# Kernel tuning notes

Measured on AMD Instinct MI355X. Metric: run time of the kernel, lower is better.

Reference implementation:

```python
import math
import jax, jax.numpy as jnp
from jax import lax
import numpy as np

D_MODEL = 1024
BATCH = 16
SEQ = 2048
DEPTH = 2

GRID_W = 64
CTX_LEN = 256
N_MIXERS = 4
GROUP_W = D_MODEL // N_MIXERS
D_MIX = N_MIXERS * GROUP_W
LN_EPS = 1e-5
CONF_K = 31
CONF_GROUPS = 4
NA_HEADS = 4
HEAD_DIM = GROUP_W // NA_HEADS
NA_KH = 8
NA_KW = 16
ROPE_BASE = 10000.0
HY_SHORT = 3
HY_BANDS = 16
HY_EMB = 1 + 2 * HY_BANDS
HY_HIDDEN = 64
HY_SIN_FREQ = 1.0
HY_MIN_DECAY = 3.0
HY_MAX_DECAY = 15.0
SSD_HEADS = 4
SSD_HEAD_DIM = GROUP_W // SSD_HEADS
SSD_GROUPS = 2
SSD_STATE = 64
SSD_CONV = 3
SSD_CHUNK = 128
XBC_W = GROUP_W + 2 * SSD_GROUPS * SSD_STATE
IN_COLS = 2 * GROUP_W + 3 * GROUP_W + 3 * GROUP_W + GROUP_W + XBC_W + 2 * SSD_HEADS
PEER_HEADS = 8
PEER_KEYS = 128
PEER_TOPK = 16
PEER_QDIM = 256
N_EXPERTS = PEER_KEYS * PEER_KEYS
PEER_BLOCK = 128


def _standardize(x):
    xf = x.astype(jnp.float32)
    mu = jnp.mean(xf, -1, keepdims=True)
    var = jnp.mean(jnp.square(xf - mu), -1, keepdims=True)
    return (xf - mu) * lax.rsqrt(var + LN_EPS)


def layer_norm(x, g, b):
    return (_standardize(x) * g + b).astype(x.dtype)


def dwconv(x, w):
    K, C = w.shape
    pad = (K - 1) // 2
    return lax.conv_general_dilated(x, w[:, None, :].astype(x.dtype), window_strides=(1,),
                                    padding=[(pad, pad)], dimension_numbers=('NWC', 'WIO', 'NWC'),
                                    feature_group_count=C)


def _split_cols(p):
    sizes = (2 * GROUP_W, 3 * GROUP_W, 3 * GROUP_W, GROUP_W, XBC_W, 2 * SSD_HEADS)
    points = [int(v) for v in np.cumsum(sizes)[:-1]]
    return jnp.split(p, points, axis=-1)


def conformer_conv(p, dw_w, dw_b, n_g, n_b):
    a, gate = jnp.split(p, 2, -1)
    u = a * jax.nn.sigmoid(gate)
    u = dwconv(u, dw_w) + dw_b
    Bsz, L, C = u.shape
    un = _standardize(u.reshape(Bsz, L, CONF_GROUPS, C // CONF_GROUPS)).reshape(Bsz, L, C)
    un = (un * n_g + n_b).astype(u.dtype)
    return jax.nn.silu(un)


def axial_rope(rows, head_dim):
    n_f = head_dim // 4
    inv = ROPE_BASE ** (-jnp.arange(n_f, dtype=jnp.float32) / n_f)
    t = jnp.arange(rows * GRID_W)
    r = (t // GRID_W).astype(jnp.float32)
    col = (t % GRID_W).astype(jnp.float32)
    ang = jnp.concatenate([r[:, None] * inv, col[:, None] * inv], -1)
    return jnp.cos(ang), jnp.sin(ang)


def apply_rope(x, cos, sin):
    x1, x2 = jnp.split(x.astype(jnp.float32), 2, -1)
    c = cos[None, :, None, :]
    s = sin[None, :, None, :]
    return jnp.concatenate([x1 * c - x2 * s, x1 * s + x2 * c], -1).astype(x.dtype)


def neighborhood_attention(q_rot, k_rot, v, q_plain, k_ctx, v_ctx, rpb):
    Bsz, S, H, d = q_rot.shape
    rows = S // GRID_W
    kh = min(NA_KH, rows)
    qg = q_rot.reshape(Bsz, rows, GRID_W, H, d)
    kg = k_rot.reshape(Bsz, rows, GRID_W, H, d)
    vg = v.reshape(Bsz, rows, GRID_W, H, d)
    qpg = q_plain.reshape(Bsz, rows, GRID_W, H, d)
    cq = jnp.arange(GRID_W)
    col_idx = jnp.clip(cq - NA_KW // 2, 0, GRID_W - NA_KW)[:, None] + jnp.arange(NA_KW)[None, :]
    col_bias_idx = col_idx - cq[:, None] + (NA_KW - 1)
    scale = d ** -0.5

    def row_block(r):
        rs = jnp.clip(r - kh // 2, 0, rows - kh)
        kr = lax.dynamic_slice_in_dim(kg, rs, kh, axis=1)[:, :, col_idx]
        vr = lax.dynamic_slice_in_dim(vg, rs, kh, axis=1)[:, :, col_idx]
        qr = lax.dynamic_index_in_dim(qg, r, axis=1, keepdims=False)
        qpr = lax.dynamic_index_in_dim(qpg, r, axis=1, keepdims=False)
        row_bias_idx = rs + jnp.arange(kh) - r + (NA_KH - 1)
        bias = rpb[:, row_bias_idx][:, :, col_bias_idx].transpose(0, 2, 1, 3)
        s_loc = jnp.einsum('bchd,bicjhd->bhcij', qr, kr).astype(jnp.float32) * scale + bias
        s_ctx = jnp.einsum('bchd,bnhd->bhcn', qpr, k_ctx).astype(jnp.float32) * scale
        logits = jnp.concatenate([s_loc.reshape(Bsz, H, GRID_W, kh * NA_KW), s_ctx], -1)
        p = jax.nn.softmax(logits, -1).astype(v.dtype)
        p_loc = p[..., :kh * NA_KW].reshape(Bsz, H, GRID_W, kh, NA_KW)
        p_ctx = p[..., kh * NA_KW:]
        return (jnp.einsum('bhcij,bicjhd->bchd', p_loc, vr)
                + jnp.einsum('bhcn,bnhd->bchd', p_ctx, v_ctx))

    out = lax.map(row_block, jnp.arange(rows))
    return out.transpose(1, 0, 2, 3, 4).reshape(Bsz, S, H * d)


def context_attention(q, k, v):
    s = jnp.einsum('bqhd,bkhd->bhqk', q, k).astype(jnp.float32) * (q.shape[-1] ** -0.5)
    p = jax.nn.softmax(s, -1).astype(v.dtype)
    return jnp.einsum('bhqk,bkhd->bqhd', p, v)


def hyena_filters(L, w1, b1, w2, b2, w3, decay):
    tn = jnp.arange(L, dtype=jnp.float32)[:, None] / L
    bands = jnp.arange(1, HY_BANDS + 1, dtype=jnp.float32)[None, :]
    ang = 2.0 * math.pi * bands * tn
    z = jnp.concatenate([tn, jnp.sin(ang), jnp.cos(ang)], -1)
    hmid = jnp.sin(HY_SIN_FREQ * (z @ w1.astype(jnp.float32) + b1.astype(jnp.float32)))
    hmid = jnp.sin(HY_SIN_FREQ * (hmid @ w2.astype(jnp.float32) + b2.astype(jnp.float32)))
    k = (hmid @ w3.astype(jnp.float32)) * jnp.exp(-tn * decay.astype(jnp.float32))
    k = k / (jnp.sum(jnp.abs(k), axis=0, keepdims=True) + 1e-6)
    return k[:, :GROUP_W], k[:, GROUP_W:]


def bidir_fftconv(u, k_fwd, k_bwd):
    L = u.shape[1]
    k2 = jnp.concatenate([k_fwd, jnp.zeros_like(k_fwd[:1]), k_bwd[1:][::-1]], 0)
    kf = jnp.fft.rfft(k2, n=2 * L, axis=0)
    uf = jnp.fft.rfft(u.astype(jnp.float32), n=2 * L, axis=1)
    return jnp.fft.irfft(uf * kf[None], n=2 * L, axis=1)[:, :L].astype(u.dtype)


def hyena(p, short_w, short_b, w1, b1, w2, b2, w3, decay, skip):
    L = p.shape[1]
    p = dwconv(p, short_w) + short_b
    x0, x1, v = jnp.split(p, 3, -1)
    k_fwd, k_bwd = hyena_filters(L, w1, b1, w2, b2, w3, decay)
    u = v * x1
    y = bidir_fftconv(u, k_fwd, k_bwd) + u * skip
    return y * x0


def segsum(a):
    T = a.shape[-1]
    a_rep = jnp.broadcast_to(a[..., None], a.shape + (T,))
    a_rep = jnp.where(jnp.tril(jnp.ones((T, T), bool), -1), a_rep, 0.0)
    s = jnp.cumsum(a_rep, axis=-2)
    return jnp.where(jnp.tril(jnp.ones((T, T), bool)), s, -jnp.inf)


def ssd_scan(x, dt, A, Bh, Ch, init_state, want_y):
    Bsz, L, H, P = x.shape
    N = Bh.shape[-1]
    nc = L // SSD_CHUNK
    xd = (x.astype(jnp.float32) * dt[..., None]).reshape(Bsz, nc, SSD_CHUNK, H, P)
    a = (dt * A).reshape(Bsz, nc, SSD_CHUNK, H).transpose(0, 3, 1, 2)
    Bc = Bh.astype(jnp.float32).reshape(Bsz, nc, SSD_CHUNK, H, N)
    Cc = Ch.astype(jnp.float32).reshape(Bsz, nc, SSD_CHUNK, H, N)
    a_cum = jnp.cumsum(a, -1)
    decay_states = jnp.exp(a_cum[..., -1:] - a_cum)
    states = jnp.einsum('bclhn,bhcl,bclhp->bchpn', Bc, decay_states, xd)
    states = jnp.concatenate([init_state[:, None], states], 1)
    decay_chunk = jnp.exp(segsum(jnp.pad(a_cum[..., -1], ((0, 0), (0, 0), (1, 0)))))
    new_states = jnp.einsum('bhzc,bchpn->bzhpn', decay_chunk, states)
    prev_states, final = new_states[:, :-1], new_states[:, -1]
    if not want_y:
        return None, final
    Lmat = jnp.exp(segsum(a))
    y_diag = jnp.einsum('bclhn,bcshn,bhcls,bcshp->bclhp', Cc, Bc, Lmat, xd)
    y_off = jnp.einsum('bclhn,bchpn,bhcl->bclhp', Cc, prev_states, jnp.exp(a_cum))
    return (y_diag + y_off).reshape(Bsz, L, H, P), final


def _flip(t):
    return jnp.flip(t, axis=1)


def ssd_bidir(z, xbc, dt_raw, init_f, init_b, want_y, conv_w, conv_b, a_log, dt_bias, d_skip, norm_g):
    Bsz, L, _ = xbc.shape
    xbc = jax.nn.silu(dwconv(xbc, conv_w) + conv_b)
    xs = xbc[..., :GROUP_W].reshape(Bsz, L, SSD_HEADS, SSD_HEAD_DIM)
    bc = xbc[..., GROUP_W:].reshape(Bsz, L, 2, SSD_GROUPS, SSD_STATE)
    rep = SSD_HEADS // SSD_GROUPS
    Bh = jnp.repeat(bc[:, :, 0], rep, axis=2)
    Ch = jnp.repeat(bc[:, :, 1], rep, axis=2)
    dt = jax.nn.softplus(dt_raw.astype(jnp.float32).reshape(Bsz, L, 2, SSD_HEADS) + dt_bias.astype(jnp.float32))
    A = -jnp.exp(a_log.astype(jnp.float32))
    y_f, s_f = ssd_scan(xs, dt[:, :, 0], A[0], Bh, Ch, init_f, want_y)
    y_b, s_b = ssd_scan(_flip(xs), _flip(dt[:, :, 1]), A[1], _flip(Bh), _flip(Ch), init_b, want_y)
    if not want_y:
        return None, s_f, s_b
    y = y_f + _flip(y_b) + xs.astype(jnp.float32) * d_skip.astype(jnp.float32)[:, None]
    yg = (y.reshape(Bsz, L, GROUP_W) * jax.nn.silu(z.astype(jnp.float32)))
    yg = yg.reshape(Bsz, L, SSD_GROUPS, GROUP_W // SSD_GROUPS)
    yg = yg * lax.rsqrt(jnp.mean(jnp.square(yg), -1, keepdims=True) + LN_EPS)
    return (yg.reshape(Bsz, L, GROUP_W) * norm_g).astype(z.dtype), s_f, s_b


def mixer_sublayer(h, hc, ctx_out, w_in, w_out, conf_dw_w, conf_dw_b, conf_norm_g, conf_norm_b, na_rpb,
                   hy_short_w, hy_short_b, hy_w1, hy_b1, hy_w2, hy_b2, hy_w3, hy_decay, hy_bias,
                   ssd_conv_w, ssd_conv_b, ssd_a_log, ssd_dt_bias, ssd_d, ssd_norm_g):
# ... rest of the reference not shown
```

## Files before the change

kernel.hip:

```cpp
#include <hip/hip_runtime.h>
#include <hip/hip_cooperative_groups.h>
#include <cstdio>
#include <cstdint>
namespace cg = cooperative_groups;

#ifndef MULTI_LAUNCH
#define MULTI_LAUNCH 0
#endif

typedef unsigned short bf16_t;
typedef __attribute__((ext_vector_type(8))) short bf16x8;
typedef __attribute__((ext_vector_type(4))) float f32x4;

#define D_MODEL 1024
#define NB 16
#define SEQ 2048
#define CTXL 256
#define NLAT 32768
#define NTOK 36864
#define PST 2816
#define NCH 36
#define LDS_BYTES 53248
#define NTHREADS 256
#define ALPHA 1.41421356237f
// ... 653 lines not shown
  if (lat) {
    const int hd = c & 63, i = hd & 31, hbase = c & ~63;
    const bool hi = hd >= 32;
    const int row = pos0 >> 6;
    const float* tc = P.ropetab; const float* ts = P.ropetab + 1024;
    for (int t = 0; t < 64; ++t) {
      const bf16_t* kr = P.Pbuf + (size_t)(tok0 + t) * PST + 768 + hbase;
      float x1 = bf2f(kr[i]), x2 = bf2f(kr[32 + i]);
      int pos = (i < 16) ? row : t;
      float cs = tc[pos * 16 + (i & 15)], sn = ts[pos * 16 + (i & 15)];
      float o = hi ? (x1 * sn + x2 * cs) : (x1 * cs - x2 * sn);
      P.krot[(size_t)(tok0 + t) * 256 + c] = f2bf(o);
    }
  }
  {
    float w[3][3], bsv[3];
#pragma unroll
    for (int q = 0; q < 3; ++q) {
      bsv[q] = P.hy_short_b[l * 768 + q * 256 + c];
#pragma unroll
      for (int k = 0; k < 3; ++k) w[q][k] = P.hy_short_w[(l * 3 + k) * 768 + q * 256 + c];
    }
    const size_t seqoff = lat ? ((size_t)b * 256 + c) * 2048 : (size_t)16 * 256 * 2048 + ((size_t)b * 256 + c) * 256;
    float pv[3], cu[3], nx[3];
#pragma unroll
    for (int q = 0; q < 3; ++q) {
      pv[q] = (pos0 > 0) ? bf2f(P.Pbuf[(size_t)(tok0 - 1) * PST + 1280 + q * 256 + c]) : 0.f;
      cu[q] = bf2f(P.Pbuf[(size_t)tok0 * PST + 1280 + q * 256 + c]);
    }
    for (int t8 = 0; t8 < 8; ++t8) {
      float uo[8], xo[8];
#pragma unroll
      for (int k = 0; k < 8; ++k) {
        int t = t8 * 8 + k;
        float r[3];
#pragma unroll
        for (int q = 0; q < 3; ++q) {
          nx[q] = (pos0 + t + 1 < len) ? bf2f(P.Pbuf[(size_t)(tok0 + t + 1) * PST + 1280 + q * 256 + c]) : 0.f;
          r[q] = w[q][0] * pv[q] + w[q][1] * cu[q] + w[q][2] * nx[q] + bsv[q];
          pv[q] = cu[q]; cu[q] = nx[q];
        }
        xo[k] = r[0]; uo[k] = r[2] * r[1];
      }
      *(uint4*)(P.uT + seqoff + pos0 + t8 * 8) = pack8(uo);
      *(uint4*)(P.x0T + seqoff + pos0 + t8 * 8) = pack8(xo);
    }
  }
}

__device__ __forceinline__ void hyfin_task(const Params& P, int l, bool lat, int b, int pos0) {
  const int c = tidx();
  const int tok0 = lat ? b * 2048 + pos0 : NLAT + b * 256 + pos0;
  const size_t seqoff = lat ? ((size_t)b * 256 + c) * 2048 : (size_t)16 * 256 * 2048 + ((size_t)b * 256 + c) * 256;
  const float skip = P.hy_bias[l * 256 + c];
  for (int t8 = 0; t8 < 8; ++t8) {
    float y[8], u[8], x0[8];
    unpack8(*(const uint4*)(P.yT + seqoff + pos0 + t8 * 8), y);
    unpack8(*(const uint4*)(P.uT + seqoff + pos0 + t8 * 8), u);
    unpack8(*(const uint4*)(P.x0T + seqoff + pos0 + t8 * 8), x0);
#pragma unroll
    for (int k = 0; k < 8; ++k)
      P.Ybuf[(size_t)(tok0 + t8 * 8 + k) * 1024 + 512 + c] = f2bf((y[k] + u[k] * skip) * x0[k]);
  }
}

__device__ __forceinline__ void hyconv_task(const Params& P, int l, bool lat, int c, int tb, unsigned char* smem) {
  const int L = lat ? 2048 : 256;
  unsigned* g = (unsigned*)smem;
  const int tid = tidx(), lane = tid & 63, wave = tid >> 6;
  __syncthreads();
  {
    const uint4* src = (const uint4*)gtab_ptr(P, l, lat ? 0 : 1, c);
    const int n16 = (4 * L * 2) / 16;
    for (int i = tid; i < n16; i += NTHREADS) ((uint4*)g)[i] = src[i];
  }
  __syncthreads();
  const int m = lane & 15, quad = lane >> 4;
  const size_t seqbase = lat ? 0 : (size_t)16 * 256 * 2048;
  const bf16_t* ub = P.uT + seqbase + ((size_t)m * 256 + c) * L + quad * 8;
  const int t0 = tb + wave * 64;
  f32x4 acc[4];
#pragma unroll
  for (int i = 0; i < 4; ++i) acc[i] = (f32x4){0.f, 0.f, 0.f, 0.f};
  for (int s0 = 0; s0 < L; s0 += 256) {
    bf16x8 ufr[8];
#pragma unroll
    for (int q = 0; q < 8; ++q) ufr[q] = *(const bf16x8*)(ub + s0 + q * 32);
#pragma unroll
    for (int q = 0; q < 8; ++q) {
#pragma unroll
      for (int i = 0; i < 4; ++i) {
        int o = (L - 1) + s0 + q * 32 - (t0 + i * 16) + quad * 8 - m;
        const unsigned* gp = g + (o & 1) * L + (o >> 1);
        uint4 tv = make_uint4(gp[0], gp[1], gp[2], gp[3]);
        acc[i] = mfma16(as_bf8(tv), ufr[q], acc[i]);
      }
    }
  }
  bf16_t* yb = P.yT + seqbase + ((size_t)m * 256 + c) * L;
#pragma unroll
  for (int i = 0; i < 4; ++i) {
    uint2 v; v.x = pack2(acc[i][0], acc[i][1]); v.y = pack2(acc[i][2], acc[i][3]);
    *(uint2*)(yb + t0 + i * 16 + quad * 4) = v;
  }
}

template <bool LOCAL>
__device__ __forceinline__ void attn_task(const Params& P, int l, int b, int r, int c0, int h, int lane) {
  const int n = lane & 15, quad = lane >> 4;
  const int qtok = LOCAL ? (b * 2048 + r * 64 + c0 + n) : (NLAT + b * 256 + c0 + n);
  const bf16_t* pq = P.Pbuf + (size_t)qtok * PST + 512 + h * 64 + quad * 8;
  const uint4 q0 = *(const uint4*)pq, q1 = *(const uint4*)(pq + 32);
  const bf16x8 qp0 = as_bf8(q0), qp1 = as_bf8(q1);
  bf16x8 qr0 = qp0, qr1 = qp1;
  const int rs = min(max(r - 4, 0), 24), kc0 = min(max(c0 - 8, 0), 32);
  const int cq = c0 + n, cs_ = min(max(cq - 8, 0), 48);
  const float* rpb = P.na_rpb + ((size_t)l * 4 + h) * 15 * 31;
  if (LOCAL) {
    float x1[8], x2[8], a[8], bq[8];
    unpack8(q0, x1); unpack8(q1, x2);
    const int pos = (quad < 2) ? r : (c0 + n);
    const float* tc = P.ropetab + pos * 16 + (quad & 1) * 8;
    const float* ts = tc + 1024;
#pragma unroll
    for (int j = 0; j < 8; ++j) { float cs = tc[j], sn = ts[j]; a[j] = x1[j] * cs - x2[j] * sn; bq[j] = x1[j] * sn + x2[j] * cs; }
    qr0 = as_bf8(pack8(a)); qr1 = as_bf8(pack8(bq));
  }
  auto local_scores = [&](int g) -> f32x4 {
    const int i = g >> 1, half = g & 1;
    const int ktok = b * 2048 + (rs + i) * 64 + kc0 + half * 16 + n;
    const bf16_t* kp = P.krot + (size_t)ktok * 256 + h * 64 + quad * 8;
    f32x4 acc = (f32x4){0.f, 0.f, 0.f, 0.f};
    acc = mfma16(*(const bf16x8*)kp, qr0, acc);
    acc = mfma16(*(const bf16x8*)(kp + 32), qr1, acc);
    const float* rb = rpb + (rs + i - r + 7) * 31;
    f32x4 o;
#pragma unroll
    for (int rr = 0; rr < 4; ++rr) {
      int kcol = kc0 + half * 16 + quad * 4 + rr;
      bool valid = (kcol >= cs_) && (kcol < cs_ + 16);
      int bi = min(max(kcol - cq + 15, 0), 30);
      o[rr] = valid ? (acc[rr] * 0.125f + rb[bi]) : -1e30f;
    }
    return o;
  };
  auto ctx_scores = [&](int g) -> f32x4 {
    const int ktok = NLAT + b * 256 + g * 16 + n;
    const bf16_t* kp = P.Pbuf + (size_t)ktok * PST + 768 + h * 64 + quad * 8;
    f32x4 acc = (f32x4){0.f, 0.f, 0.f, 0.f};
    acc = mfma16(*(const bf16x8*)kp, qp0, acc);
    acc = mfma16(*(const bf16x8*)(kp + 32), qp1, acc);
    return acc * 0.125f;
  };
  float mx = -1e30f;
  if (LOCAL) {
#pragma unroll 2
    for (int g = 0; g < 16; ++g) { f32x4 v = local_scores(g); mx = fmaxf(mx, fmaxf(fmaxf(v[0], v[1]), fmaxf(v[2], v[3]))); }
  }
#pragma unroll 2
  for (int g = 0; g < 16; ++g) { f32x4 v = ctx_scores(g); mx = fmaxf(mx, fmaxf(fmaxf(v[0], v[1]), fmaxf(v[2], v[3]))); }
  mx = fmaxf(mx, __shfl_xor(mx, 16)); mx = fmaxf(mx, __shfl_xor(mx, 32));
  float sum = 0.f;
  f32x4 O[4];
#pragma unroll
  for (int i = 0; i < 4; ++i) O[i] = (f32x4){0.f, 0.f, 0.f, 0.f};
  if (LOCAL) {
#pragma unroll 1
    for (int i = 0; i < 8; ++i) {
      f32x4 va = local_scores(2 * i), vb = local_scores(2 * i + 1);
      float pa[4], pbv[4];
#pragma unroll
      for (int rr = 0; rr < 4; ++rr) { pa[rr] = __expf(va[rr] - mx); pbv[rr] = __expf(vb[rr] - mx); sum += pa[rr] + pbv[rr]; }
      uint4 pb; pb.x = pack2(pa[0], pa[1]); pb.y = pack2(pa[2], pa[3]); pb.z = pack2(pbv[0], pbv[1]); pb.w = pack2(pbv[2], pbv[3]);
      const int tbase = (rs + i) * 64 + kc0 + quad * 4;
#pragma unroll
      for (int dt = 0; dt < 4; ++dt) {
        const bf16_t* vp = P.vt_lat + ((size_t)(b * 4 + h) * 64 + dt * 16 + n) * 2048 + tbase;
        uint2 lo = *(const uint2*)vp, hi = *(const uint2*)(vp + 16);
        O[dt] = mfma16(as_bf8(make_uint4(lo.x, lo.y, hi.x, hi.y)), as_bf8(pb), O[dt]);
      }
    }
  }
#pragma unroll 1
  for (int k = 0; k < 8; ++k) {
    f32x4 va = ctx_scores(2 * k), vb = ctx_scores(2 * k + 1);
    float pa[4], pbv[4];
#pragma unroll
    for (int rr = 0; rr < 4; ++rr) { pa[rr] = __expf(va[rr] - mx); pbv[rr] = __expf(vb[rr] - mx); sum += pa[rr] + pbv[rr]; }
    uint4 pb; pb.x = pack2(pa[0], pa[1]); pb.y = pack2(pa[2], pa[3]); pb.z = pack2(pbv[0], pbv[1]); pb.w = pack2(pbv[2], pbv[3]);
#pragma unroll
    for (int dt = 0; dt < 4; ++dt) {
      const bf16_t* vp = P.vt_ctx + ((size_t)(b * 4 + h) * 64 + dt * 16 + n) * 256 + k * 32 + quad * 4;
      uint2 lo = *(const uint2*)vp, hi = *(const uint2*)(vp + 16);
      O[dt] = mfma16(as_bf8(make_uint4(lo.x, lo.y, hi.x, hi.y)), as_bf8(pb), O[dt]);
    }
  }
  sum += __shfl_xor(sum, 16); sum += __shfl_xor(sum, 32);
  const float inv = 1.f / sum;
  bf16_t* yo = P.Ybuf + (size_t)qtok * 1024 + 256 + h * 64 + quad * 4;
#pragma unroll
  for (int dt = 0; dt < 4; ++dt) {
    uint2 v; v.x = pack2(O[dt][0] * inv, O[dt][1] * inv); v.y = pack2(O[dt][2] * inv, O[dt][3] * inv);
    *(uint2*)(yo + dt * 16) = v;
  }
}

template <bool PASS3>
__device__ __forceinline__ void ssd_task(const Params& P, int l, int b, int g, int ch, unsigned char* smem) {
  _Float16* xs = (_Float16*)smem;
  _Float16* Bs = xs + 64 * 128;
  _Float16* Cs = Bs + 64 * 64;
  float* dts = (float*)(Cs + 64 * 64);
  float* decs = dts + 256;
  float* as_ = decs + 256;
  _Float16* yt = (_Float16*)(as_ + 256);
  const int tid = tidx();
  const bool lat = ch >= 4;
  const int len = lat ? 2048 : 256;
  const int pos0 = lat ? (ch - 4) * 64 : ch * 64;
  const int tok0 = lat ? b * 2048 + pos0 : NLAT + b * 256 + pos0;
  __syncthreads();
  {
    const int col = (tid < 128) ? g * 128 + tid : (tid < 192 ? 256 + g * 64 + (tid - 128) : 384 + g * 64 + (tid - 192));
    const float w0 = P.ssd_conv_w[(l * 3 + 0) * 512 + col], w1 = P.ssd_conv_w[(l * 3 + 1) * 512 + col], w2 = P.ssd_conv_w[(l * 3 + 2) * 512 + col];
    const float bs = P.ssd_conv_b[l * 512 + col];
    const bf16_t* pp = P.Pbuf + (size_t)tok0 * PST + 2304 + col;
    float pv = (pos0 > 0) ? bf2f(pp[-(ptrdiff_t)PST]) : 0.f;
    float cu = bf2f(pp[0]);
    _Float16* dst = (tid < 128) ? xs + tid : (tid < 192 ? Bs + (tid - 128) : Cs + (tid - 192));
    const int dstride = (tid < 128) ? 128 : 64;
    for (int t = 0; t < 64; ++t) {
      float nx = (pos0 + t + 1 < len) ? bf2f(pp[(size_t)(t + 1) * PST]) : 0.f;
      float v = siluf_(w0 * pv + w1 * cu + w2 * nx + bs);
      dst[t * dstride] = (_Float16)v;
      pv = cu; cu = nx;
    }
    {
      const int t = tid >> 2, k = tid & 3, dir = k >> 1, hh = k & 1, head = g * 2 + hh;
      float raw = P.dtbuf[(size_t)(tok0 + t) * 8 + dir * 4 + head] + P.ssd_dt_bias[(l * 2 + dir) * 4 + head];
      float dtv = (raw > 20.f) ? raw : log1pf(expf(raw));
      float a = -dtv * expf(P.ssd_a_log[(l * 2 + dir) * 4 + head]);
      dts[tid] = dtv; as_[tid] = a; decs[tid] = expf(a);
    }
    if (PASS3) for (int i = tid; i < 64 * 128; i += NTHREADS) yt[i] = (_Float16)0.f;
  }
  __syncthreads();
  const int hh = tid >> 7, p = (tid >> 1) & 63, nh = tid & 1;
  const int head = g * 2 + hh;
  float stf[32], stb[32];
  float* sf = P.sst + ((((size_t)b * 2 + 0) * 4 + head) * NCH + ch) * 4096 + p * 64 + nh * 32;
  float* sb = P.sst + ((((size_t)b * 2 + 1) * 4 + head) * NCH + ch) * 4096 + p * 64 + nh * 32;
  if (PASS3) {
#pragma unroll
    for (int i = 0; i < 8; ++i) {
      float4 a = *(const float4*)(sf + i * 4); stf[i * 4] = a.x; stf[i * 4 + 1] = a.y; stf[i * 4 + 2] = a.z; stf[i * 4 + 3] = a.w;
      float4 c = *(const float4*)(sb + i * 4); stb[i * 4] = c.x; stb[i * 4 + 1] = c.y; stb[i * 4 + 2] = c.z; stb[i * 4 + 3] = c.w;
    }
  } else {
#pragma unroll
    for (int i = 0; i < 32; ++i) { stf[i] = 0.f; stb[i] = 0.f; }
  }
  for (int k = 0; k < 64; ++k) {
    {
      const float dtv = dts[k * 4 + hh], dec = decs[k * 4 + hh];
      const float xd = (float)xs[k * 128 + hh * 64 + p] * dtv;
      const _Float16* br = Bs + k * 64 + nh * 32;
#pragma unroll
      for (int i = 0; i < 32; ++i) stf[i] = stf[i] * dec + xd * (float)br[i];
      if (PASS3) {
        const _Float16* cr = Cs + k * 64 + nh * 32;
        float y0 = 0.f, y1 = 0.f, y2 = 0.f, y3 = 0.f;
#pragma unroll
        for (int i = 0; i < 32; i += 4) { y0 += stf[i] * (float)cr[i]; y1 += stf[i + 1] * (float)cr[i + 1]; y2 += stf[i + 2] * (float)cr[i + 2]; y3 += stf[i + 3] * (float)cr[i + 3]; }
        float y = (y0 + y1) + (y2 + y3);
        y += __shfl_xor(y, 1);
        if (nh == 0) { _Float16* yp = yt + k * 128 + hh * 64 + p; *yp = (_Float16)((float)*yp + y); }
      }
    }
    {
      const int kk = 63 - k;
      const float dtv = dts[kk * 4 + 2 + hh], dec = decs[kk * 4 + 2 + hh];
      const float xd = (float)xs[kk * 128 + hh * 64 + p] * dtv;
      const _Float16* br = Bs + kk * 64 + nh * 32;
#pragma unroll
      for (int i = 0; i < 32; ++i) stb[i] = stb[i] * dec + xd * (float)br[i];
      if (PASS3) {
        const _Float16* cr = Cs + kk * 64 + nh * 32;
        float y0 = 0.f, y1 = 0.f, y2 = 0.f, y3 = 0.f;
#pragma unroll
        for (int i = 0; i < 32; i += 4) { y0 += stb[i] * (float)cr[i]; y1 += stb[i + 1] * (float)cr[i + 1]; y2 += stb[i + 2] * (float)cr[i + 2]; y3 += stb[i + 3] * (float)cr[i + 3]; }
        float y = (y0 + y1) + (y2 + y3);
        y += __shfl_xor(y, 1);
        if (nh == 0) { _Float16* yp = yt + kk * 128 + hh * 64 + p; *yp = (_Float16)((float)*yp + y); }
      }
    }
  }
  if (!PASS3) {
#pragma unroll
    for (int i = 0; i < 8; ++i) {
      *(float4*)(sf + i * 4) = make_float4(stf[i * 4], stf[i * 4 + 1], stf[i * 4 + 2], stf[i * 4 + 3]);
      *(float4*)(sb + i * 4) = make_float4(stb[i * 4], stb[i * 4 + 1], stb[i * 4 + 2], stb[i * 4 + 3]);
    }
    if (tid < 4) {
      const int dir = tid >> 1, h2 = tid & 1;
      float a = 0.f;
      for (int t = 0; t < 64; ++t) a += as_[t * 4 + tid];
      P.ssumA[(((size_t)b * 2 + dir) * 4 + g * 2 + h2) * NCH + ch] = a;
    }
  } else {
    __syncthreads();
    const int t = tid >> 2, part = tid & 3;
    const int hd = g * 2 + (part >> 1);
    const float dsk = P.ssd_d[l * 4 + hd];
    float val[32];
    float sq = 0.f;
    const bf16_t* zr = P.Pbuf + (size_t)(tok0 + t) * PST + 2048 + g * 128 + part * 32;
#pragma unroll
    for (int i = 0; i < 32; ++i) {
      int cc = part * 32 + i;
      float y = (float)yt[t * 128 + cc] + (float)xs[t * 128 + cc] * dsk;
      float z = bf2f(zr[i]);
      y *= siluf_(z);
      val[i] = y; sq += y * y;
    }
    sq += __shfl_xor(sq, 1); sq += __shfl_xor(sq, 2);
    const float rinv = rsqrtf(sq * (1.f / 128.f) + LN_EPS);
    bf16_t* yo = P.Ybuf + (size_t)(tok0 + t) * 1024 + 768 + g * 128 + part * 32;
    const float* ngp = P.ssd_norm_g + l * 256 + g * 128 + part * 32;
#pragma unroll
    for (int i8 = 0; i8 < 4; ++i8) {
      float f[8];
#pragma unroll
      for (int j = 0; j < 8; ++j) f[j] = val[i8 * 8 + j] * rinv * ngp[i8 * 8 + j];
      *(uint4*)(yo + i8 * 8) = pack8(f);
    }
  }
}

__device__ __forceinline__ void ssd_prefix_task(const Params& P, int bdh, int part) {
  const int dir = (bdh >> 2) & 1;
  float* base = P.sst + (size_t)bdh * NCH * 4096 + part * 256 + tidx();
  const float* sa = P.ssumA + (size_t)bdh * NCH;
  float carry = 0.f;
  for (int i = 0; i < NCH; ++i) {
    int ch = dir ? (i < 4 ? 3 - i : 39 - i) : i;
    float loc = base[(size_t)ch * 4096];
    base[(size_t)ch * 4096] = carry;
    carry = expf(sa[ch]) * carry + loc;
  }
// ... 11 lines not shown
#pragma unroll
      for (int i = 0; i < 16; ++i) {
        int lq = i ^ j;
        if (lq > i) { if ((i & k) == 0) CE_DESC(a[i], a[lq]) else CE_ASC(a[i], a[lq]) }
      }
}
__device__ __forceinline__ void merge16_desc(int* a, const int* b) {
#pragma unroll
  for (int i = 0; i < 16; ++i) a[i] = max(a[i], b[15 - i]);
#pragma unroll
  for (int j = 8; j > 0; j >>= 1)
#pragma unroll
    for (int i = 0; i < 16; ++i) {
      int lq = i ^ j;
      if (lq > i) CE_DESC(a[i], a[lq])
    }
}

__device__ __forceinline__ void gemm_acc32(const bf16_t* __restrict__ A, int lda, const bf16_t* __restrict__ Bt, int ldb,
                                           int K, int m0, int n0, unsigned char* smem, f32x4 (&acc)[4][4]) {
  bf16_t* As = (bf16_t*)smem;
  bf16_t* Bs = As + 2 * 128 * 40;
  const int tid = tidx(), lane = tid & 63, wave = tid >> 6;
  const int wm = wave >> 1, wn = wave & 1;
  const int lr = tid >> 1, lh = tid & 1;
  const bf16_t* ag = A + (size_t)(m0 + lr) * lda + lh * 16;
  const bf16_t* bg = Bt + (size_t)(n0 + lr) * ldb + lh * 16;
#pragma unroll
  for (int i = 0; i < 4; ++i)
#pragma unroll
    for (int j = 0; j < 4; ++j) acc[i][j] = (f32x4){0.f, 0.f, 0.f, 0.f};
  uint4 ra0 = *(const uint4*)ag, ra1 = *(const uint4*)(ag + 8);
  uint4 rb0 = *(const uint4*)bg, rb1 = *(const uint4*)(bg + 8);
  __syncthreads();
  {
    bf16_t* pa = As + lr * 40 + lh * 16; bf16_t* pb = Bs + lr * 40 + lh * 16;
    *(uint4*)pa = ra0; *(uint4*)(pa + 8) = ra1; *(uint4*)pb = rb0; *(uint4*)(pb + 8) = rb1;
  }
  __syncthreads();
  const int nk = K >> 5;
  for (int kt = 0; kt < nk; ++kt) {
    const int cur = kt & 1;
    if (kt + 1 < nk) {
      const bf16_t* a2 = ag + (kt + 1) * 32; const bf16_t* b2 = bg + (kt + 1) * 32;
      ra0 = *(const uint4*)a2; ra1 = *(const uint4*)(a2 + 8); rb0 = *(const uint4*)b2; rb1 = *(const uint4*)(b2 + 8);
    }
    const bf16_t* as = As + cur * 5120 + (wm * 64 + (lane & 15)) * 40 + (lane >> 4) * 8;
    const bf16_t* bs = Bs + cur * 5120 + (wn * 64 + (lane & 15)) * 40 + (lane >> 4) * 8;
    bf16x8 afr[4];
#pragma unroll
    for (int j = 0; j < 4; ++j) afr[j] = *(const bf16x8*)(bs + j * 16 * 40);
#pragma unroll
    for (int i = 0; i < 4; ++i) {
      const bf16x8 bfr = *(const bf16x8*)(as + i * 16 * 40);
#pragma unroll
      for (int j = 0; j < 4; ++j) acc[i][j] = mfma16(afr[j], bfr, acc[i][j]);
    }
    if (kt + 1 < nk) {
      bf16_t* pa = As + (cur ^ 1) * 5120 + lr * 40 + lh * 16; bf16_t* pb = Bs + (cur ^ 1) * 5120 + lr * 40 + lh * 16;
      *(uint4*)pa = ra0; *(uint4*)(pa + 8) = ra1; *(uint4*)pb = rb0; *(uint4*)(pb + 8) = rb1;
    }
    __syncthreads();
  }
}

__device__ __forceinline__ void peer_topk_task(const Params& P, int l, int tm, int h, unsigned char* smem) {
  float* sc = (float*)smem;
  int* fin = (int*)(smem + 33280);
  const int tid = tidx(), lane = tid & 63, wave = tid >> 6;
  const int wm = wave >> 1, wn = wave & 1;
  const int row64 = tid & 63, quarter = tid >> 6;
  int* K1 = (int*)(smem + 40960);
  int* K2a = (int*)(smem + 49152);
#pragma unroll
  for (int pp = 0; pp < 2; ++pp) {
    const bf16_t* A = P.qbuf + (h * 2 + pp) * 128;
    const bf16_t* Bt = P.keysb + ((size_t)(l * 8 + h) * 2 + pp) * 128 * 128;
#pragma unroll 1
    for (int half = 0; half < 2; ++half) {
      {
        f32x4 acc[4][4];
        gemm_acc32(A, 2048, Bt, 128, 128, tm * 128, 0, smem, acc);
        if (wm == half) {
#pragma unroll
          for (int i = 0; i < 4; ++i)
#pragma unroll
            for (int j = 0; j < 4; ++j) {
              float* d = sc + (i * 16 + (lane & 15)) * 129 + wn * 64 + j * 16 + (lane >> 4) * 4;
              d[0] = acc[i][j][0]; d[1] = acc[i][j][1]; d[2] = acc[i][j][2]; d[3] = acc[i][j][3];
            }
        }
      }
      __syncthreads();
      int run[16];
#pragma unroll
      for (int i = 0; i < 16; ++i) run[i] = (int)0x80000000;
#pragma unroll 1
      for (int grp = 0; grp < 2; ++grp) {
        int cur[16];
#pragma unroll
        for (int i = 0; i < 16; ++i) {
          int col = quarter * 32 + grp * 16 + i;
          cur[i] = (f2key(sc[row64 * 129 + col]) & ~127) | col;
        }
        sort16_desc(cur);
        merge16_desc(run, cur);
      }
      if (quarter != 0) {
#pragma unroll
        for (int i = 0; i < 16; ++i) sc[row64 * 129 + quarter * 32 + i] = __int_as_float(run[i]);
      }
      __syncthreads();
      if (quarter == 0) {
#pragma unroll 1
        for (int q = 1; q < 4; ++q) {
          int oth[16];
#pragma unroll
          for (int i = 0; i < 16; ++i) oth[i] = __float_as_int(sc[row64 * 129 + q * 32 + i]);
          merge16_desc(run, oth);
        }
        if (half == 0) {
#pragma unroll
          for (int i = 0; i < 16; ++i) { if (pp == 0) K1[row64 * 16 + i] = run[i]; else K2a[row64 * 16 + i] = run[i]; }
        } else {
#pragma unroll
          for (int i = 0; i < 16; ++i) fin[row64 * 16 + i] = run[i];
        }
      }
      __syncthreads();
    }
    if (pp == 0 && tid >= 64 && tid < 128) {
#pragma unroll
      for (int i = 0; i < 16; ++i) K1[tid * 16 + i] = fin[(tid - 64) * 16 + i];
    }
    __syncthreads();
  }
  const int row = tid & 127, half = tid >> 7;
  int* lists = (int*)smem;
  if (half == 0) {
#pragma unroll
    for (int i = 0; i < 16; ++i) { lists[row * 33 + i] = K1[row * 16 + i]; lists[row * 33 + 16 + i] = (row < 64) ? K2a[row * 16 + i] : fin[(row - 64) * 16 + i]; }
  }
  if (half == 0) {
    float v2[16];
#pragma unroll
    for (int i = 0; i < 16; ++i) v2[i] = key2f(lists[row * 33 + 16 + i] & ~127);
    int run[16];
    {
      const float v0 = key2f(lists[row * 33] & ~127);
#pragma unroll
      for (int j = 0; j < 16; ++j) run[j] = (f2key(v0 + v2[j]) & ~255) | (15 - j);
    }
#pragma unroll 1
    for (int i = 1; i < 8; ++i) {
      int cur[16];
      const float vi = key2f(lists[row * 33 + i] & ~127);
#pragma unroll
      for (int j = 0; j < 16; ++j) cur[j] = (f2key(vi + v2[j]) & ~255) | (i * 16 + 15 - j);
      merge16_desc(run, cur);
    }
    {
      int cur[16];
#pragma unroll
      for (int k = 0; k < 8; ++k) cur[k] = (f2key(key2f(lists[row * 33 + 8 + k] & ~127) + v2[0]) & ~255) | ((8 + k) * 16 + 15);
#pragma unroll
      for (int k = 8; k < 16; ++k) cur[k] = (int)0x80000000;
      merge16_desc(run, cur);
    }
    const float c0 = key2f(run[0] & ~255);
    float sum = 0.f;
#pragma unroll
    for (int k = 0; k < 16; ++k) sum += __expf(key2f(run[k] & ~255) - c0);
    const float inv = 1.f / sum;
    const int T = tm * 128 + row;
    int* eo = P.eidx + (size_t)T * 128 + h * 16;
    float* go = P.egate + (size_t)T * 128 + h * 16;
#pragma unroll
    for (int k = 0; k < 16; ++k) {
      int ci = run[k] & 255;
      int i = ci >> 4, j = 15 - (ci & 15);
      int i1 = lists[row * 33 + i] & 127, i2 = lists[row * 33 + 16 + j] & 127;
      eo[k] = i1 * 128 + i2;
      go[k] = __expf(key2f(run[k] & ~255) - c0) * inv;
    }
  }
}

#define XB_TMO      128
#define XB_XCNT(j)  (256  + 64 * (j))
#define XB_XSUB(j)  (1280 + 64 * (j))
#define XB_XGEN(j)  (2304 + 64 * (j))
#define XB_TOP      3328
#define XB_TOPGEN   3392
#define XCD_BAR_WORDS 3456
#define XB_SPIN_CAP (1u << 18)
#define LAS __attribute__((address_space(3)))

__device__ __forceinline__ unsigned xb_ld(unsigned* p)              { return __hip_atomic_load(p, __ATOMIC_RELAXED, __HIP_MEMORY_SCOPE_AGENT); }
__device__ __forceinline__ unsigned xb_add(unsigned* p, unsigned v) { return __hip_atomic_fetch_add(p, v, __ATOMIC_RELAXED, __HIP_MEMORY_SCOPE_AGENT); }
__device__ __forceinline__ unsigned xb_xcc_id() { return (unsigned)__builtin_amdgcn_s_getreg((3 << 11) | 20) & 0xFu; }
#define XB_SPIN(cond, bar) do { unsigned _sp = 0; while (cond) { __builtin_amdgcn_s_sleep(1); \
    if ((++_sp & 255u) == 0u) { if (xb_ld(&(bar)[XB_TMO])) break; if (_sp > XB_SPIN_CAP) { atomicAdd(&(bar)[XB_TMO], 1u); break; } } } } while (0)

struct XcdBarrier {
    unsigned* bar; unsigned x;
    volatile LAS unsigned* st;
};

__device__ __forceinline__ XcdBarrier xcd_barrier_post(unsigned* bar, volatile LAS unsigned* st) {
    XcdBarrier b; b.bar = bar; b.x = xb_xcc_id(); b.st = st;
    if (threadIdx.x == 0) (void)xb_add(&bar[XB_XCNT(b.x)], 1u);
    return b;
}
__device__ __forceinline__ void xcd_barrier_complete(unsigned* bar, unsigned x, unsigned& nloc, unsigned& nx) {
    const unsigned G = gridDim.x * gridDim.y * gridDim.z;
    unsigned sum, cnt, mine, sp = 0u;
    for (;;) {
        sum = 0u; cnt = 0u; mine = 0u;
#pragma unroll
        for (unsigned j = 0; j < 16; ++j) { const unsigned c = xb_ld(&bar[XB_XCNT(j)]); sum += c; cnt += (c > 0u) ? 1u : 0u; mine = (j == x) ? c : mine; }
        if (sum == G) break;
        __builtin_amdgcn_s_sleep(1);
        if ((++sp & 255u) == 0u) { if (xb_ld(&bar[XB_TMO])) break; if (sp > XB_SPIN_CAP) { atomicAdd(&bar[XB_TMO], 1u); break; } }
    }
    nloc = mine > 0u ? mine : 1u; nx = cnt > 0u ? cnt : 1u;
}

__device__ __forceinline__ void xcd_barrier(const XcdBarrier& b) {
    asm volatile("s_waitcnt vmcnt(0)" ::: "memory");
    __syncthreads();
    if (threadIdx.x == 0) {
        unsigned* bar = b.bar;
        __builtin_amdgcn_s_waitcnt(0);
        unsigned nloc = b.st[0], nx = b.st[1];
        if (nloc == 0u) { xcd_barrier_complete(bar, b.x, nloc, nx); b.st[0] = nloc; b.st[1] = nx; }
        const unsigned old = xb_add(&bar[XB_XSUB(b.x)], 1u);
        const unsigned gen = old / nloc;
        if (old + 1u == (gen + 1u) * nloc) {
            __builtin_amdgcn_fence(__ATOMIC_RELEASE, "agent");
            asm volatile("s_waitcnt vmcnt(0)" ::: "memory");
            const unsigned og = xb_add(&bar[XB_TOP], 1u);
            const unsigned tg = og / nx;
            if (og + 1u == (tg + 1u) * nx) xb_add(&bar[XB_TOPGEN], 1u);
            else XB_SPIN(xb_ld(&bar[XB_TOPGEN]) == tg, bar);
            __builtin_amdgcn_fence(__ATOMIC_ACQUIRE, "agent");
            xb_add(&bar[XB_XGEN(b.x)], 1u);
            asm volatile("s_waitcnt vmcnt(0)" ::: "memory");
        } else {
            XB_SPIN(xb_ld(&bar[XB_XGEN(b.x)]) == gen, bar);
            __builtin_amdgcn_fence(__ATOMIC_ACQUIRE, "agent");
            asm volatile("s_waitcnt vmcnt(0)" ::: "memory");
        }
    }
    __syncthreads();
}


__device__ __forceinline__ int next_task(unsigned* cnt, int* slot) {
  __syncthreads();
  if (tidx() == 0) *slot = (int)__hip_atomic_fetch_add(cnt, 1u, __ATOMIC_RELAXED, __HIP_MEMORY_SCOPE_AGENT);
  __syncthreads();
  return *slot;
}
enum { PH_PRE0 = 0, PH_PRE1, PH_PRE2, PH_L1, PH_L2, PH_L3, PH_L4, PH_L5, PH_L6, PH_L7, PH_L8, PH_L9, PH_L9W, PH_L9B, PH_L9C, PH_COUNT };
struct XInfo { int slot, nx, rank, nloc; };
#define QCNT(i) (XCD_BAR_WORDS + 16 * 64 + 64 * (i))

template <int ph>
__device__ __forceinline__ void run_phase(const Params& P, const XInfo& X, int l, unsigned char* smem, const bool rep = false) {
  const int nb = gridDim.x, bid = blockIdx.x, tid = tidx(), lane = tid & 63, wave = tid >> 6;
  const int rbid = nb - 1 - bid;
  __shared__ int sQ;
  const int ntok = (l == 0) ? NTOK : NLAT;
  const int mt_out = ntok / 128;
  switch (ph) {
    case PH_PRE0: {
      for (int u = bid; u < 768; u += nb) modpart_task(P, u / 384, (u / 24) % 16, u % 24, smem);
      for (int u = rbid; u < 2 * 46 * 16; u += nb) { int ll = u / 736, r = u % 736; transpose_task(P.w_in + (size_t)ll * 1024 * 2824, P.wt_in + (size_t)ll * 2944 * 1024, 1024, 2824, (r % 16) * 64, (r / 16) * 64, smem); }
      for (int u = bid; u < 2 * 16 * 16; u += nb) { int ll = u / 256, r = u % 256; transpose_task(P.w_out + (size_t)ll * 1024 * 1024, P.wt_out + (size_t)ll * 1024 * 1024, 1024, 1024, (r % 16) * 64, (r / 16) * 64, smem); }
      for (int u = rbid; u < 2 * 32 * 16; u += nb) { int ll = u / 512, r = u % 512; transpose_task(P.peer_wq + (size_t)ll * 1024 * 2048, P.wt_q + (size_t)ll * 2048 * 1024, 1024, 2048, (r % 16) * 64, (r / 16) * 64, smem); }
      for (int u = bid; u < 256; u += nb) {
        size_t o = ((size_t)u * 256 + tid) * 8; float f[8];
#pragma unroll
        for (int j = 0; j < 8; ++j) f[j] = P.peer_keys[o + j];
        *(uint4*)(P.keysb + o) = pack8(f);
      }
      for (int u = rbid; u < 2 * 576; u += nb) { int ll = u / 576, r = u % 576; if (r < 512) hm2_task(P, ll, 0, r, smem); else hm2_task(P, ll, 1, r - 512, smem); }
      if (bid == nb - 1) {
        for (int i = tid; i < 1024; i += NTHREADS) {
          int pos = i >> 4, f = i & 15;
          float inv = powf(10000.f, -(float)f / 16.f);
          float ang = (float)pos * inv;
          P.ropetab[i] = cosf(ang); P.ropetab[1024 + i] = sinf(ang);
        }
      }
    } break;
    case PH_PRE1: {
      for (int t = bid; t < 816; t += nb) {
        int i = t * 256 + tid;
        int ll = i / (17 * 6144), rem = i % (17 * 6144), col = rem % 6144;
        float a = P.b_ada[ll * 6144 + col];
#pragma unroll
        for (int ks = 0; ks < 16; ++ks) a += P.modp[((size_t)ll * 16 + ks) * 17 * 6144 + rem];
        P.mod[i] = a;
      }
      for (int u = rbid; u < 2048; u += nb) filt_task(P, u >> 10, (u >> 9) & 1, u & 511, smem);
    } break;
    case PH_PRE2: {
      for (int T = bid * 4 + wave; T < NTOK; T += nb * 4) hmod0_token(P, T, lane);
    } break;
    case PH_L1: {
      const int ntile = (NTOK / 128) * 23;
      bf16_t* Pb = P.Pbuf; float* dtb = P.dtbuf;
      const bf16_t* Ain = P.Ybuf; const bf16_t* Win = P.wt_in + (size_t)l * 2944 * 1024;
      for (int t = bid; t < ntile; t += nb) {
        int tm = t / 23, tn = t % 23;
        gemm_tile32(Ain, 1024, Win, 1024, 1024, tm * 128, tn * 128, smem, [&](int m, int n, f32x4 v) {
          if (n < 2816) { uint2 o; o.x = pack2(v[0], v[1]); o.y = pack2(v[2], v[3]); *(uint2*)(Pb + (size_t)m * PST + n) = o; }
          else if (n < 2824) { *(float4*)(dtb + (size_t)m * 8 + (n - 2816)) = make_float4(v[0], v[1], v[2], v[3]); }
// ... 306 lines not shown
```

Before: 6.697 ms.

## Use online softmax in neighbourhood attention and full 16x16 PEER candidate merge

Neighbourhood attention drops its separate max pass, which recomputed all QK scores. It now processes scores in blocks of eight with an online-softmax rescale, so each score is computed once. The PEER top-k merge loop now covers all 16 row candidates instead of 8 rows plus a first-column shortcut. That adds merge work and looks like a correctness change rather than a speed change.

```diff
diff --git a/kernel.hip b/kernel.hip
--- a/kernel.hip
+++ b/kernel.hip
@@ -829,49 +829,41 @@
     acc = mfma16(*(const bf16x8*)(kp + 32), qp1, acc);
     return acc * 0.125f;
   };
-  float mx = -1e30f;
-  if (LOCAL) {
-#pragma unroll 2
-    for (int g = 0; g < 16; ++g) { f32x4 v = local_scores(g); mx = fmaxf(mx, fmaxf(fmaxf(v[0], v[1]), fmaxf(v[2], v[3]))); }
-  }
-#pragma unroll 2
-  for (int g = 0; g < 16; ++g) { f32x4 v = ctx_scores(g); mx = fmaxf(mx, fmaxf(fmaxf(v[0], v[1]), fmaxf(v[2], v[3]))); }
-  mx = fmaxf(mx, __shfl_xor(mx, 16)); mx = fmaxf(mx, __shfl_xor(mx, 32));
-  float sum = 0.f;
+  float mx = -1e30f, sum = 0.f;
   f32x4 O[4];
 #pragma unroll
   for (int i = 0; i < 4; ++i) O[i] = (f32x4){0.f, 0.f, 0.f, 0.f};
-  if (LOCAL) {
-#pragma unroll 1
-    for (int i = 0; i < 8; ++i) {
-      f32x4 va = local_scores(2 * i), vb = local_scores(2 * i + 1);
+  auto block = [&](const bool loc, const int sb) {
+    f32x4 sc[8];
+#pragma unroll
+    for (int q = 0; q < 8; ++q) sc[q] = loc ? local_scores(sb * 8 + q) : ctx_scores(sb * 8 + q);
+    float bm = -1e30f;
+#pragma unroll
+    for (int q = 0; q < 8; ++q) bm = fmaxf(bm, fmaxf(fmaxf(sc[q][0], sc[q][1]), fmaxf(sc[q][2], sc[q][3])));
+    bm = fmaxf(bm, __shfl_xor(bm, 16)); bm = fmaxf(bm, __shfl_xor(bm, 32));
+    const float mnew = fmaxf(mx, bm);
+    const float scale = __expf(mx - mnew);
+    mx = mnew; sum *= scale;
+#pragma unroll
+    for (int dt = 0; dt < 4; ++dt) O[dt] *= scale;
+#pragma unroll
+    for (int pr = 0; pr < 4; ++pr) {
+      const int ip = sb * 4 + pr;
       float pa[4], pbv[4];
 #pragma unroll
-      for (int rr = 0; rr < 4; ++rr) { pa[rr] = __expf(va[rr] - mx); pbv[rr] = __expf(vb[rr] - mx); sum += pa[rr] + pbv[rr]; }
+      for (int rr = 0; rr < 4; ++rr) { pa[rr] = __expf(sc[2 * pr][rr] - mx); pbv[rr] = __expf(sc[2 * pr + 1][rr] - mx); sum += pa[rr] + pbv[rr]; }
       uint4 pb; pb.x = pack2(pa[0], pa[1]); pb.y = pack2(pa[2], pa[3]); pb.z = pack2(pbv[0], pbv[1]); pb.w = pack2(pbv[2], pbv[3]);
-      const int tbase = (rs + i) * 64 + kc0 + quad * 4;
 #pragma unroll
       for (int dt = 0; dt < 4; ++dt) {
-        const bf16_t* vp = P.vt_lat + ((size_t)(b * 4 + h) * 64 + dt * 16 + n) * 2048 + tbase;
+        const bf16_t* vp = loc ? P.vt_lat + ((size_t)(b * 4 + h) * 64 + dt * 16 + n) * 2048 + (rs + ip) * 64 + kc0 + quad * 4
+                               : P.vt_ctx + ((size_t)(b * 4 + h) * 64 + dt * 16 + n) * 256 + ip * 32 + quad * 4;
         uint2 lo = *(const uint2*)vp, hi = *(const uint2*)(vp + 16);
         O[dt] = mfma16(as_bf8(make_uint4(lo.x, lo.y, hi.x, hi.y)), as_bf8(pb), O[dt]);
       }
     }
-  }
-#pragma unroll 1
-  for (int k = 0; k < 8; ++k) {
-    f32x4 va = ctx_scores(2 * k), vb = ctx_scores(2 * k + 1);
-    float pa[4], pbv[4];
-#pragma unroll
-    for (int rr = 0; rr < 4; ++rr) { pa[rr] = __expf(va[rr] - mx); pbv[rr] = __expf(vb[rr] - mx); sum += pa[rr] + pbv[rr]; }
-    uint4 pb; pb.x = pack2(pa[0], pa[1]); pb.y = pack2(pa[2], pa[3]); pb.z = pack2(pbv[0], pbv[1]); pb.w = pack2(pbv[2], pbv[3]);
-#pragma unroll
-    for (int dt = 0; dt < 4; ++dt) {
-      const bf16_t* vp = P.vt_ctx + ((size_t)(b * 4 + h) * 64 + dt * 16 + n) * 256 + k * 32 + quad * 4;
-      uint2 lo = *(const uint2*)vp, hi = *(const uint2*)(vp + 16);
-      O[dt] = mfma16(as_bf8(make_uint4(lo.x, lo.y, hi.x, hi.y)), as_bf8(pb), O[dt]);
-    }
-  }
+  };
+  if (LOCAL) { block(true, 0); block(true, 1); }
+  block(false, 0); block(false, 1);
   sum += __shfl_xor(sum, 16); sum += __shfl_xor(sum, 32);
   const float inv = 1.f / sum;
   bf16_t* yo = P.Ybuf + (size_t)qtok * 1024 + 256 + h * 64 + quad * 4;
@@ -1189,19 +1181,11 @@
       for (int j = 0; j < 16; ++j) run[j] = (f2key(v0 + v2[j]) & ~255) | (15 - j);
     }
 #pragma unroll 1
-    for (int i = 1; i < 8; ++i) {
+    for (int i = 1; i < 16; ++i) {
       int cur[16];
       const float vi = key2f(lists[row * 33 + i] & ~127);
 #pragma unroll
       for (int j = 0; j < 16; ++j) cur[j] = (f2key(vi + v2[j]) & ~255) | (i * 16 + 15 - j);
-      merge16_desc(run, cur);
-    }
-    {
-      int cur[16];
-#pragma unroll
-      for (int k = 0; k < 8; ++k) cur[k] = (f2key(key2f(lists[row * 33 + 8 + k] & ~127) + v2[0]) & ~255) | ((8 + k) * 16 + 15);
-#pragma unroll
-      for (int k = 8; k < 16; ++k) cur[k] = (int)0x80000000;
       merge16_desc(run, cur);
     }
     const float c0 = key2f(run[0] & ~255);
```

Result: no change. 6.656 ms (-0.6%).
